# Kernel tuning notes

Measured on AMD Instinct MI355X. Metric: run time of the kernel, lower is better.

Reference implementation:

```python
import math
import jax
import jax.numpy as jnp
from jax import lax

D_MODEL = 2048
BATCH = 2
SEQ = 4096
DEPTH = 4

N_MIXERS = 2
N_CONV_LAYERS = (DEPTH + 1) // 2
N_NSA_LAYERS = DEPTH // 2
CONV_WIDTH = 3
NSA_HEADS = 16
NSA_HEAD_DIM = 128
NSA_KV_GROUPS = 4
NSA_HPG = NSA_HEADS // NSA_KV_GROUPS
NSA_Q_COLS = NSA_HEADS * NSA_HEAD_DIM
NSA_KV_COLS = NSA_KV_GROUPS * NSA_HEAD_DIM
NSA_N_KV = 6
NSA_GATE_COLS = 3 * NSA_HEADS
NSA_IN_COLS = NSA_Q_COLS + NSA_N_KV * NSA_KV_COLS + NSA_GATE_COLS
CMP_BLOCK = 32
CMP_STRIDE = 16
CMP_HIDDEN = 256
SEL_BLOCK = 64
SEL_TOPK = 16
WINDOW = 512
Q_BLOCK = 128
FORCE_SCORE = 1e4
NEG_INF = -1e30
REL_BUCKETS = 32
REL_MAX_DIST = 128
PEER_HEADS = 8
PEER_NKEYS = 128
PEER_EXPERTS = PEER_NKEYS ** 2
PEER_DKEY = 256
PEER_TOPK = 16
PEER_CHUNK = 128
NORM_EPS = 1e-6


def rmsnorm(x, g):
    xf = x.astype(jnp.float32)
    y = xf * lax.rsqrt(jnp.mean(xf * xf, axis=-1, keepdims=True) + NORM_EPS)
    return (y * g.astype(jnp.float32)).astype(x.dtype)


def masked_softmax(logits, valid):
    z = jnp.where(valid, logits.astype(jnp.float32), NEG_INF)
    return jax.nn.softmax(z, axis=-1) * valid


def t5_bucket(dist):
    n = jnp.maximum(dist, 0)
    max_exact = REL_BUCKETS // 2
    nf = jnp.maximum(n, 1).astype(jnp.float32)
    large = max_exact + (jnp.log(nf / max_exact) / math.log(REL_MAX_DIST / max_exact)
                         * (REL_BUCKETS - max_exact)).astype(jnp.int32)
    large = jnp.minimum(large, REL_BUCKETS - 1)
    return jnp.where(n < max_exact, n, large)


def shortconv_mixer(h, w_in, conv_k, w_out):
    D = h.shape[-1]
    b_gate, c_gate, u = jnp.split(h @ w_in, 3, axis=-1)
    z = c_gate * u
    zc = lax.conv_general_dilated(z, conv_k[:, None, :], window_strides=(1,),
                                  padding=[(CONV_WIDTH - 1, 0)],
                                  dimension_numbers=('NWC', 'WIO', 'NWC'),
                                  feature_group_count=D)
    return (b_gate * zc) @ w_out


def compress_blocks(tok, blk_idx, pos, w1, w2):
    B, G, _, dh = tok.shape
    blocks = tok[:, :, blk_idx] + pos
    flat = blocks.reshape(B, G, blk_idx.shape[0], CMP_BLOCK * dh)
    return jax.nn.gelu(flat @ w1) @ w2


def nsa_mixer(h, w_in, cmp_pos_k, cmp_pos_v, cmp_w1_k, cmp_w2_k, cmp_w1_v, cmp_w2_v, w_out, rel_bias):
    B, S, _ = h.shape
    G, R, dh = NSA_KV_GROUPS, NSA_HPG, NSA_HEAD_DIM
    n_c = (S - CMP_BLOCK) // CMP_STRIDE + 1
    n_sel = S // SEL_BLOCK
    k_top = min(SEL_TOPK, n_sel)
    nq = S // Q_BLOCK
    scale = dh ** -0.5

    proj = h @ w_in
    q = proj[..., :NSA_Q_COLS].reshape(B, S, G, R, dh).transpose(0, 2, 3, 1, 4)
    kv = proj[..., NSA_Q_COLS:NSA_Q_COLS + NSA_N_KV * NSA_KV_COLS]
    kv = kv.reshape(B, S, NSA_N_KV, G, dh).transpose(2, 0, 3, 1, 4)
    k_cmp_tok, v_cmp_tok, k_sel, v_sel, k_win, v_win = kv[0], kv[1], kv[2], kv[3], kv[4], kv[5]
    gate_logits = proj[..., NSA_Q_COLS + NSA_N_KV * NSA_KV_COLS:].astype(jnp.float32)
    gates = jax.nn.sigmoid(gate_logits).reshape(B, S, 3, G, R).transpose(2, 0, 3, 4, 1)[..., None]

    blk_idx = jnp.arange(n_c)[:, None] * CMP_STRIDE + jnp.arange(CMP_BLOCK)[None]
    k_c = compress_blocks(k_cmp_tok, blk_idx, cmp_pos_k, cmp_w1_k, cmp_w2_k)
    v_c = compress_blocks(v_cmp_tok, blk_idx, cmp_pos_v, cmp_w1_v, cmp_w2_v)
    c_start = jnp.arange(n_c) * CMP_STRIDE
    c_end = c_start + CMP_BLOCK - 1
    j_sel = jnp.arange(n_sel)
    overlap = ((c_start[:, None] < (j_sel[None] + 1) * SEL_BLOCK)
               & (j_sel[None] * SEL_BLOCK <= c_end[:, None])).astype(jnp.float32)

    k_blocks = k_sel.reshape(B, G, n_sel, SEL_BLOCK, dh)
    v_blocks = v_sel.reshape(B, G, n_sel, SEL_BLOCK, dh)
    kw_pad = jnp.pad(k_win, ((0, 0), (0, 0), (WINDOW, 0), (0, 0)))
    vw_pad = jnp.pad(v_win, ((0, 0), (0, 0), (WINDOW, 0), (0, 0)))
    b_ix = jnp.arange(B)[:, None, None, None]
    g_ix = jnp.arange(G)[None, :, None, None]
    rb_heads = rel_bias.reshape(REL_BUCKETS, G, R)

    def head_bias(dist):
        return jnp.moveaxis(rb_heads[t5_bucket(dist)], (2, 3), (0, 1))

    def block(args):
        q_blk, i = args
        t = i * Q_BLOCK + jnp.arange(Q_BLOCK)
        dist_c = t[:, None] - c_end[None]
        lc = jnp.einsum('bgrqd,bgcd->bgrqc', q_blk, k_c) * scale + head_bias(dist_c)
        p_c = masked_softmax(lc, dist_c >= 0)
        o_c = jnp.einsum('bgrqc,bgcd->bgrqd', p_c.astype(v_c.dtype), v_c)
        imp = jnp.einsum('bgrqc,cj->bgqj', p_c, overlap)
        cur = t // SEL_BLOCK
        forced = (j_sel[None] == 0) | (j_sel[None] == cur[:, None]) | (j_sel[None] == cur[:, None] - 1)
        causal_j = j_sel[None] * SEL_BLOCK <= t[:, None]
        score = jnp.where(forced, FORCE_SCORE, jnp.where(causal_j, imp, -1.0))
        _, sel = lax.top_k(score, k_top)
        kg = k_blocks[b_ix, g_ix, sel]
        vg = v_blocks[b_ix, g_ix, sel]
        pos_s = sel[..., None] * SEL_BLOCK + jnp.arange(SEL_BLOCK)
        dist_s = t[:, None, None] - pos_s
        bias_s = jnp.moveaxis(rb_heads[t5_bucket(dist_s), g_ix[..., None]], -1, 2)
        ls = jnp.einsum('bgrqd,bgqkld->bgrqkl', q_blk, kg) * scale + bias_s
        p_s = masked_softmax(ls.reshape(B, G, R, Q_BLOCK, k_top * SEL_BLOCK),
                             (dist_s >= 0).reshape(B, G, 1, Q_BLOCK, k_top * SEL_BLOCK))
        p_s = p_s.reshape(B, G, R, Q_BLOCK, k_top, SEL_BLOCK)
        o_s = jnp.einsum('bgrqkl,bgqkld->bgrqd', p_s.astype(vg.dtype), vg)
        kw = lax.dynamic_slice_in_dim(kw_pad, i * Q_BLOCK, Q_BLOCK + WINDOW, axis=2)
        vw = lax.dynamic_slice_in_dim(vw_pad, i * Q_BLOCK, Q_BLOCK + WINDOW, axis=2)
        pos_w = i * Q_BLOCK - WINDOW + jnp.arange(Q_BLOCK + WINDOW)
        dist_w = t[:, None] - pos_w[None]
        valid_w = (dist_w >= 0) & (dist_w < WINDOW) & (pos_w[None] >= 0)
        lw = jnp.einsum('bgrqd,bgkd->bgrqk', q_blk, kw) * scale + head_bias(dist_w)
        p_w = masked_softmax(lw, valid_w)
        o_w = jnp.einsum('bgrqk,bgkd->bgrqd', p_w.astype(vw.dtype), vw)
        return o_c, o_s, o_w

    q_blocks = jnp.moveaxis(q.reshape(B, G, R, nq, Q_BLOCK, dh), 3, 0)
    o_c, o_s, o_w = lax.map(block, (q_blocks, jnp.arange(nq)))

    def unblock(o):
        return jnp.moveaxis(o, 0, 3).reshape(B, G, R, S, dh)

    o = gates[0] * unblock(o_c) + gates[1] * unblock(o_s) + gates[2] * unblock(o_w)
    o = o.transpose(0, 3, 1, 2, 4).reshape(B, S, NSA_Q_COLS).astype(h.dtype)
    return o @ w_out


def peer_ffn(h, w_q, sub_keys, u_emb, v_emb):
    B, S, D = h.shape
    T = B * S
    xt = h.reshape(T, D)
    q = (xt @ w_q).reshape(T, PEER_HEADS, 2, PEER_DKEY // 2)
    s = jnp.einsum('thpd,hpnd->thpn', q, sub_keys).astype(jnp.float32)
    s1, i1 = lax.top_k(s[:, :, 0], PEER_TOPK)
    s2, i2 = lax.top_k(s[:, :, 1], PEER_TOPK)
    cand = (s1[..., :, None] + s2[..., None, :]).reshape(T, PEER_HEADS, PEER_TOPK * PEER_TOPK)
    cand_idx = (i1[..., :, None] * PEER_NKEYS + i2[..., None, :]).reshape(T, PEER_HEADS, PEER_TOPK * PEER_TOPK)
    top_s, top_pos = lax.top_k(cand, PEER_TOPK)
    idx = jnp.take_along_axis(cand_idx, top_pos, axis=-1).reshape(T, PEER_HEADS * PEER_TOPK)
    gate = jax.nn.softmax(top_s, axis=-1).reshape(T, PEER_HEADS * PEER_TOPK).astype(h.dtype)
    n_chunk = T // PEER_CHUNK

    def chunk(args):
        x_c, idx_c, g_c = args
        act = jax.nn.gelu(jnp.einsum('ckd,cd->ck', u_emb[idx_c], x_c))
        return jnp.einsum('ck,ckd->cd', g_c * act, v_emb[idx_c])

    out = lax.map(chunk, (xt.reshape(n_chunk, PEER_CHUNK, D),
                          idx.reshape(n_chunk, PEER_CHUNK, -1),
                          gate.reshape(n_chunk, PEER_CHUNK, -1)))
    return out.reshape(B, S, D)


def setup_inputs(seed: int = 0) -> dict:
    key = jax.random.key(seed)
    ks = jax.random.split(key, 22)
    D = D_MODEL
    dh = NSA_HEAD_DIM

    def nrm(k, shape, scale):
        return jax.random.normal(k, shape, jnp.float32) * scale

    return {
        'x': nrm(ks[0], (BATCH, SEQ, D), 1.0),
        'rel_bias': nrm(ks[1], (REL_BUCKETS, NSA_HEADS), 0.5),
        'mix_norm': 1.0 + nrm(ks[2], (DEPTH, D), 0.01),
        'ffn_norm': 1.0 + nrm(ks[3], (DEPTH, D), 0.01),
        'final_norm': 1.0 + nrm(ks[4], (D,), 0.01),
        'conv_w_in': nrm(ks[5], (N_CONV_LAYERS, D, 3 * D), D ** -0.5),
        'conv_kernel': nrm(ks[6], (N_CONV_LAYERS, CONV_WIDTH, D), CONV_WIDTH ** -0.5),
        'conv_w_out': nrm(ks[7], (N_CONV_LAYERS, D, D), D ** -0.5),
        'nsa_w_in': nrm(ks[8], (N_NSA_LAYERS, D, NSA_IN_COLS), D ** -0.5),
        'nsa_cmp_pos_k': nrm(ks[9], (N_NSA_LAYERS, CMP_BLOCK, dh), 0.02),
        'nsa_cmp_pos_v': nrm(ks[10], (N_NSA_LAYERS, CMP_BLOCK, dh), 0.02),
        'nsa_cmp_w1_k': nrm(ks[11], (N_NSA_LAYERS, CMP_BLOCK * dh, CMP_HIDDEN), (CMP_BLOCK * dh) ** -0.5),
        'nsa_cmp_w2_k': nrm(ks[12], (N_NSA_LAYERS, CMP_HIDDEN, dh), CMP_HIDDEN ** -0.5),
# ... rest of the reference not shown
```

## Files before the change

### kernel.hip

```cpp
#include <hip/hip_runtime.h>
#include <cstdio>
#include <cstdint>

#ifndef MK_N_LAUNCHES
#define MK_N_LAUNCHES 1
#endif

#ifndef PROBE_MASK
#define PROBE_MASK 0
#endif
#ifndef PROBE_TSKIP
#define PROBE_TSKIP 0
#endif
#define PROBE_U ((PROBE_MASK >> 14) & 1)
#define PROBE_V ((PROBE_MASK >> 15) & 1)
#define PROBE_UF ((PROBE_MASK >> 16) & 1)
#define PROBE_VF ((PROBE_MASK >> 17) & 1)
#define PROBE_UC ((PROBE_MASK >> 18) & 1)
#define LAS __attribute__((address_space(3)))
#define GAS __attribute__((address_space(1)))
typedef unsigned short bf16_t;
typedef short bf16x8 __attribute__((ext_vector_type(8)));
typedef short s16x4 __attribute__((ext_vector_type(4)));
typedef short v4i16_t __attribute__((ext_vector_type(4)));
// ... 507 lines not shown
    }
#undef TR_DECODE
    const size_t gt = (size_t)F.vcu * 512 + F.tid, NGT = (size_t)F.G * 512;
    for (size_t ch = gt; ch < (size_t)DEPTH * DM * DM / 8; ch += 2 * NGT) {
        f32x4 v[2][2]; float gk[2];
#pragma unroll
        for (int q = 0; q < 2; ++q) { const size_t e = (ch + q * NGT) * 8; const int i = (int)(e / ((size_t)DM * DM)), k = (int)((e / DM) % DM); gk[q] = a.ffn_norm[i * DM + k];
            v[q][0] = *(const f32x4*)(a.peer_w_q + e); v[q][1] = *(const f32x4*)(a.peer_w_q + e + 4); }
#pragma unroll
        for (int q = 0; q < 2; ++q) { const size_t e = (ch + q * NGT) * 8; const f32x4 v0 = v[q][0] * gk[q], v1 = v[q][1] * gk[q];
            u32x4 o; o.x = cvtpk(v0[0], v0[1]); o.y = cvtpk(v0[2], v0[3]); o.z = cvtpk(v1[0], v1[1]); o.w = cvtpk(v1[2], v1[3]);
            *(u32x4*)((bf16_t*)(ws + WS_WQN) + e) = o; }
    }
    for (size_t ch = gt; ch < (size_t)DEPTH * 2048 * 256 / 8; ch += NGT) {
        const size_t e = ch * 8; const int col = (int)(e & 255), row = (int)((e >> 8) & 2047), i = (int)(e >> 19);
        const int p = (row >> 7) & 1; u32x4 o = (u32x4){0u, 0u, 0u, 0u};
        if ((col >> 7) == p) { const float* src = a.peer_sub_keys + ((size_t)i * 2048 + row) * 128 + (col & 127);
            const f32x4 v0 = *(const f32x4*)src, v1 = *(const f32x4*)(src + 4);
            o.x = cvtpk(v0[0], v0[1]); o.y = cvtpk(v0[2], v0[3]); o.z = cvtpk(v1[0], v1[1]); o.w = cvtpk(v1[2], v1[3]); }
        *(u32x4*)((bf16_t*)(ws + WS_KEYSPAD) + e) = o;
    }
    convert_expert_rows(a, ws, F.lane, 0, 2 * NEXP, gw, NGW, ((PROBE_MASK >> 12) & 1) ? 2 : 1);
    for (int m = gw; m < T; m += NGW) {
        const float* xr = a.x + (size_t)m * DM; bf16_t* hb = (bf16_t*)(ws + WS_HB) + (size_t)m * DM; float s = 0.f;
#pragma unroll
        for (int j = 0; j < 4; ++j) { const int e0 = 512 * j + 8 * F.lane; const f32x4 v0 = *(const f32x4*)(xr + e0), v1 = *(const f32x4*)(xr + e0 + 4);
            s += (v0[0] * v0[0] + v0[1] * v0[1]) + (v0[2] * v0[2] + v0[3] * v0[3]) + (v1[0] * v1[0] + v1[1] * v1[1]) + (v1[2] * v1[2] + v1[3] * v1[3]);
            u32x4 o; o.x = cvtpk(v0[0], v0[1]); o.y = cvtpk(v0[2], v0[3]); o.z = cvtpk(v1[0], v1[1]); o.w = cvtpk(v1[2], v1[3]); *(u32x4*)(hb + e0) = o; }
        s = wave_sum(s);
        if (F.lane < 32) ((float*)(ws + WS_SSQ))[(size_t)m * 32 + F.lane] = F.lane == 0 ? s : 0.f;
    }
}

template <class Sched>
__device__ __forceinline__ void fill_rstd(const Frame& F, const Sched& S, const float* ssq) {
    LAS float* rs = (LAS float*)(F.lds + RS_OFF);
    pg8::Unit u;
    for (int i = 0; S.next(i, u); ++i) {
        if (F.tid < 256) { const f32x4* p = (const f32x4*)(ssq + ((size_t)u.pm * 256 + F.tid) * 32); float s = 0.f;
#pragma unroll
            for (int k = 0; k < 8; ++k) { const f32x4 v = p[k]; s += (v[0] + v[1]) + (v[2] + v[3]); }
            rs[i * 256 + F.tid] = rsqrtf(s * (1.0f / DM) + EPS); }
    }
    __syncthreads();
}

__device__ __forceinline__ void conv_gate_phase(const Frame& F, const bf16_t* Bg, const bf16_t* Z, const float* ck, bf16_t* Y) {
    const int gt = F.vcu * 512 + F.tid, NGT = F.G * 512;
    for (int it = gt; it < (T / 16) * 256; it += NGT) {
        const int c8 = (it & 255) * 8, r0 = (it >> 8) * 16, s0 = r0 & (SEQ - 1);
        float k0[8], k1[8], k2[8];
        *(f32x4*)k0 = *(const f32x4*)(ck + c8); *(f32x4*)(k0 + 4) = *(const f32x4*)(ck + c8 + 4);
        *(f32x4*)k1 = *(const f32x4*)(ck + DM + c8); *(f32x4*)(k1 + 4) = *(const f32x4*)(ck + DM + c8 + 4);
        *(f32x4*)k2 = *(const f32x4*)(ck + 2 * DM + c8); *(f32x4*)(k2 + 4) = *(const f32x4*)(ck + 2 * DM + c8 + 4);
        u32x4 z1 = (u32x4){0u, 0u, 0u, 0u}, z2 = z1;
        if (s0 >= 1) z1 = *(const u32x4*)(Z + (size_t)(r0 - 1) * DM + c8);
        if (s0 >= 2) z2 = *(const u32x4*)(Z + (size_t)(r0 - 2) * DM + c8);
#pragma unroll
        for (int h = 0; h < 2; ++h) {
            u32x4 zz[8], bb[8];
#pragma unroll
            for (int i = 0; i < 8; ++i) { zz[i] = *(const u32x4*)(Z + (size_t)(r0 + 8 * h + i) * DM + c8); bb[i] = *(const u32x4*)(Bg + (size_t)(r0 + 8 * h + i) * DM + c8); }
#pragma unroll
            for (int i = 0; i < 8; ++i) {
                const u32x4 z0 = zz[i], bg = bb[i]; u32x4 o;
#pragma unroll
                for (int j = 0; j < 4; ++j) {
                    const float lo = bf_lo(bg[j]) * (k0[2 * j] * bf_lo(z2[j]) + k1[2 * j] * bf_lo(z1[j]) + k2[2 * j] * bf_lo(z0[j]));
                    const float hi = bf_hi(bg[j]) * (k0[2 * j + 1] * bf_hi(z2[j]) + k1[2 * j + 1] * bf_hi(z1[j]) + k2[2 * j + 1] * bf_hi(z0[j]));
                    o[j] = cvtpk(lo, hi);
                }
                *(u32x4*)(Y + (size_t)(r0 + 8 * h + i) * DM + c8) = o;
                z2 = z1; z1 = z0;
            }
        }
    }
}

__device__ __forceinline__ void cmp_finalize_phase(const Frame& F, const bf16_t* slab, const float* bias1p  , const float* w2k, const float* w2v, bf16_t* KC, bf16_t* VC) {
    LAS float* bpart = (LAS float*)(F.lds);
    LAS unsigned char* hid = F.lds + 8192;
    const int w = F.wave;
    for (int it = F.vcu; it < 256; it += F.G) {
        int ln = F.lane; asm volatile("" : "+v"(ln));
        const int kv = it >> 7, row0 = (it & 127) * 16;
        __syncthreads();
        u32x2 hv[2][8];
#pragma unroll
        for (int rr = 0; rr < 2; ++rr)
#pragma unroll
            for (int ks = 0; ks < 8; ++ks) hv[rr][ks] = *(const u32x2*)(slab + ((size_t)(ks * 2 + kv) * 2048 + row0 + 2 * w + rr) * 256 + 4 * ln);
        { f32x4 bs = (f32x4){0.f, 0.f, 0.f, 0.f};
#pragma unroll
          for (int c = 0; c < 8; ++c) bs += *(const f32x4*)(bias1p + ((size_t)kv * 64 + 8 * w + c) * 256 + 4 * ln);
          *(LAS f32x4*)(bpart + w * 256 + 4 * ln) = bs; }
        const float* w2 = (kv ? w2v : w2k) + 16 * w + (ln & 15) + (size_t)(8 * (ln >> 4)) * 128;
        float wf[8][8];
#pragma unroll
        for (int s_ = 0; s_ < 8; ++s_)
#pragma unroll
            for (int j = 0; j < 8; ++j) wf[s_][j] = w2[(size_t)(32 * s_ + j) * 128];
        __syncthreads();
        f32x4 bias = (f32x4){0.f, 0.f, 0.f, 0.f};
#pragma unroll
        for (int c = 0; c < 8; ++c) bias += *(const LAS f32x4*)(bpart + c * 256 + 4 * ln);
#pragma unroll
        for (int rr = 0; rr < 2; ++rr) {
            f32x4 h = bias;
#pragma unroll
            for (int ks = 0; ks < 8; ++ks) { h[0] += bf_lo(hv[rr][ks].x); h[1] += bf_hi(hv[rr][ks].x); h[2] += bf_lo(hv[rr][ks].y); h[3] += bf_hi(hv[rr][ks].y); }
            u32x2 o; o.x = cvtpk(gelu_tanh(h[0]), gelu_tanh(h[1])); o.y = cvtpk(gelu_tanh(h[2]), gelu_tanh(h[3]));
            *(LAS u32x2*)(hid + (2 * w + rr) * 528 + 8 * ln) = o;
        }
        __syncthreads();
        f32x4 acc = (f32x4){0.f, 0.f, 0.f, 0.f};
        const int fr = ln & 15, fq = ln >> 4;
#pragma unroll
        for (int s_ = 0; s_ < 8; ++s_) {
            const bf16x8 hf = *(const LAS bf16x8*)(hid + fr * 528 + 64 * s_ + 16 * fq);
            u32x4 wp; wp.x = cvtpk(wf[s_][0], wf[s_][1]); wp.y = cvtpk(wf[s_][2], wf[s_][3]); wp.z = cvtpk(wf[s_][4], wf[s_][5]); wp.w = cvtpk(wf[s_][6], wf[s_][7]);
            acc = __builtin_amdgcn_mfma_f32_16x16x32_bf16(__builtin_bit_cast(bf16x8, wp), hf, acc, 0, 0, 0);
        }
        const int row = row0 + fr;
        u32x2 o; o.x = cvtpk(acc[0], acc[1]); o.y = cvtpk(acc[2], acc[3]);
        if ((row & 255) == 255) o = (u32x2){0u, 0u};
        *(u32x2*)((kv ? VC : KC) + (size_t)row * 128 + 16 * w + 4 * fq) = o;
    }
}

namespace att {
constexpr int KS0 = 0  , VS0 = 32768  , STG = 81920, STGW = 32 * 272, IMPA = STG, IMPC = STG + 16384  , MASK = STG + 8 * STGW, LUT = MASK + 512;
static_assert(LUT + 2048 <= RING_BYTES && IMPC + 16384 <= MASK, "attention LDS");
constexpr float NEG = -1e30f, DEFER_THR = 8.0f;
__device__ __forceinline__ unsigned off_a(unsigned row, unsigned ch) { return 2048u * (row >> 3) + 512u * (ch >> 2) + 64u * (row & 7u) + 16u * ((ch & 3u) ^ ((row >> 2) & 3u)); }
__device__ __forceinline__ s16x4 vtr(const LAS unsigned char* p) { return __builtin_bit_cast(s16x4, __builtin_amdgcn_ds_read_tr16_b64_v4i16((LAS v4i16_t*)p)); }
__device__ __forceinline__ int t5_bucket(int d) {
    if (d < 16) return d;
    int b = 16;
    b += d >= 19; b += d >= 21; b += d >= 24; b += d >= 27; b += d >= 31; b += d >= 35; b += d >= 40; b += d >= 46; b += d >= 52; b += d >= 59; b += d >= 67; b += d >= 77; b += d >= 87; b += d >= 99; b += d >= 113;
    return b;
}
__device__ __forceinline__ unsigned dma_src_off(unsigned s) {
    const unsigned rhi = s >> 7, chi = (s >> 5) & 3u, rlo = (s >> 2) & 7u, cx = s & 3u, row = (rhi << 3) | rlo, x = ((row >> 2) & 3u), ch = (chi << 2) | (cx ^ x);
    return row * 256u + ch * 16u;
}
template <bool WITHV> __device__ __forceinline__ void tile_dma(LAS unsigned char* lds, int ks, int vs, const bf16_t* kb, const bf16_t* vb, const unsigned (&goff)[2], int w) {
#pragma unroll
    for (int i = 0; i < 2; ++i) {
        __builtin_amdgcn_global_load_lds((const unsigned*)((const char*)kb + goff[i]), (LAS unsigned*)(lds + KS0 + ks * 16384 + (8 * i + w) * 1024), 16, 0, 0);
        if (WITHV) __builtin_amdgcn_global_load_lds((const unsigned*)((const char*)vb + goff[i]), (LAS unsigned*)(lds + VS0 + vs * 16384 + (8 * i + w) * 1024), 16, 0, 0);
    }
}
#define ATT_WAITBAR() asm volatile("s_waitcnt vmcnt(0) lgkmcnt(0)\n\ts_barrier" ::: "memory")
__device__ __forceinline__ void qk_tiles(f32x16& s0, f32x16& s1, const LAS unsigned char* lds, const bf16x8 (&qf)[8], int lane, float init = 0.f) {
    const unsigned r32 = lane & 31, hh = lane >> 5;
    const unsigned b0 = 2048u * (r32 >> 3) + 64u * (r32 & 7u) + 16u * ((0u + hh) ^ ((r32 >> 2) & 3u)), b1 = 2048u * (r32 >> 3) + 64u * (r32 & 7u) + 16u * ((2u + hh) ^ ((r32 >> 2) & 3u));
    bf16x8 k0[8], k1[8];
#pragma unroll
    for (int ks = 0; ks < 8; ++ks) k0[ks] = *(const LAS bf16x8*)(lds + ((ks & 1) ? b1 : b0) + 512u * (ks >> 1));
#pragma unroll
    for (int ks = 0; ks < 4; ++ks) k1[ks] = *(const LAS bf16x8*)(lds + ((ks & 1) ? b1 : b0) + 8192u + 512u * (ks >> 1));
    __builtin_amdgcn_sched_barrier(0);
#pragma unroll
    for (int i = 0; i < 16; ++i) { s0[i] = init; s1[i] = init; }
#pragma unroll
    for (int ks = 0; ks < 8; ++ks) s0 = __builtin_amdgcn_mfma_f32_32x32x16_bf16(k0[ks], qf[ks], s0, 0, 0, 0);
    __builtin_amdgcn_sched_barrier(0);
#pragma unroll
    for (int ks = 4; ks < 8; ++ks) k1[ks] = *(const LAS bf16x8*)(lds + ((ks & 1) ? b1 : b0) + 8192u + 512u * (ks >> 1));
#pragma unroll
    for (int ks = 0; ks < 8; ++ks) s1 = __builtin_amdgcn_mfma_f32_32x32x16_bf16(k1[ks], qf[ks], s1, 0, 0, 0);
    __builtin_amdgcn_sched_barrier(0);
}
__device__ __forceinline__ bf16x8 pack8(const f32x16& p, int s) {
    u32x4 w; w.x = cvtpk(p[8 * s + 0], p[8 * s + 1]); w.y = cvtpk(p[8 * s + 2], p[8 * s + 3]); w.z = cvtpk(p[8 * s + 4], p[8 * s + 5]); w.w = cvtpk(p[8 * s + 6], p[8 * s + 7]);
    return __builtin_bit_cast(bf16x8, w);
}
__device__ __forceinline__ void pack_p(bf16x8 (&pf)[4], const f32x16& p0, const f32x16& p1) {
#pragma unroll
    for (int c = 0; c < 4; ++c) pf[c] = pack8((c >> 1) ? p1 : p0, c & 1);
}
__device__ __forceinline__ void pv_mma(f32x16 (&O)[4], const LAS unsigned char* vt, const bf16x8 (&pf)[4], int lane) {
    const unsigned hh = lane >> 5, blk = (lane >> 4) & 1, q = (lane & 15) >> 2, p = lane & 3;
    const unsigned bv0 = 64u * (4u * hh + q) + 16u * ((2u * blk + (p >> 1)) ^ ((0u + hh) & 3u)) + 8u * (p & 1u);
    const unsigned bv1 = 64u * (4u * hh + q) + 16u * ((2u * blk + (p >> 1)) ^ ((2u + hh) & 3u)) + 8u * (p & 1u);
#pragma unroll
    for (int h2 = 0; h2 < 2; ++h2) {
        bf16x8 va[2][4];
#pragma unroll
        for (int c = 0; c < 2; ++c)
#pragma unroll
            for (int dt = 0; dt < 4; ++dt) { const s16x4 lo = vtr(vt + bv0 + 2048u * (2 * (c + 2 * h2)) + 512u * dt), hi = vtr(vt + bv1 + 2048u * (2 * (c + 2 * h2) + 1) + 512u * dt); va[c][dt] = __builtin_shufflevector(lo, hi, 0, 1, 2, 3, 4, 5, 6, 7); }
        __builtin_amdgcn_sched_barrier(0);
#pragma unroll
        for (int c = 0; c < 2; ++c)
#pragma unroll
            for (int dt = 0; dt < 4; ++dt) O[dt] = __builtin_amdgcn_mfma_f32_32x32x16_bf16(va[c][dt], pf[c + 2 * h2], O[dt], 0, 0, 0);
        __builtin_amdgcn_sched_barrier(0);
    }
}
__device__ __forceinline__ float xmax32(float v) { auto rr = __builtin_amdgcn_permlane32_swap(__float_as_uint(v), __float_as_uint(v), false, false); return __builtin_fmaxf(__uint_as_float(rr[0]), __uint_as_float(rr[1])); }
__device__ __forceinline__ float xsum32(float v) { auto rr = __builtin_amdgcn_permlane32_swap(__float_as_uint(v), __float_as_uint(v), false, false); return __uint_as_float(rr[0]) + __uint_as_float(rr[1]); }
__device__ __forceinline__ int crow(int reg, int hh) { return (reg & 3) + 8 * (reg >> 2) + 4 * hh; }

template <int BR> __device__ __forceinline__ void tile_fix(f32x16& s, int pos0, int tq, int hh, bool near, bool masked, bool lanesel, const LAS float* lut) {
    if (near || masked) {
        constexpr int STEP = BR == 0 ? 16 : 1;
        int d0 = tq - (BR == 0 ? 16 * pos0 + 31 : pos0) - STEP * 4 * hh;
        asm volatile("" : "+v"(d0));
#pragma unroll
        for (int i = 0; i < 16; ++i) {
            const int dist = d0 - STEP * ((i & 3) + 8 * (i >> 2));
            bool ok = dist >= 0; if (BR == 2) ok = ok && dist < 512; if (BR == 1) ok = ok && lanesel;
            float v = s[i];
            if (near) { const int dc = dist < 0 ? 0 : (dist > 127 ? 127 : dist); v += lut[dc]; }
            s[i] = ok ? v : NEG;
        }
    }
}

template <int BR> __device__ __forceinline__ void online_front(f32x16 (&O)[4], float& m, float& l, bf16x8 (&pf)[4], const LAS unsigned char* kt, const bf16x8 (&qf)[8], int lane, int pos0, int tq, bool near, bool masked, bool lanesel, const LAS float* lut) {
    const int hh = lane >> 5;
    const bool fresh = m <= -1e20f;
    const float ref = lanesel ? (fresh ? 0.f : m) : 1e30f;
    f32x16 s0, s1; qk_tiles(s0, s1, kt, qf, lane, -ref);
    tile_fix<BR>(s0, pos0, tq, hh, near, masked, true, lut); tile_fix<BR>(s1, pos0 + 32, tq, hh, near, masked, true, lut);
    float mx = NEG;
#pragma unroll
    for (int i = 0; i < 16; ++i) { mx = __builtin_fmaxf(mx, s0[i]); mx = __builtin_fmaxf(mx, s1[i]); }
    mx = lanesel ? mx : NEG;
    mx = xmax32(mx);
    const bool grow = fresh ? (mx > -1e20f) : (mx > DEFER_THR);
    if (__any(grow)) {
        const float shift = grow ? mx : 0.f, alpha = fresh ? 1.0f : __builtin_amdgcn_exp2f(-shift);
        m = grow ? ref + mx : m; l *= alpha;
#pragma unroll
        for (int dt = 0; dt < 4; ++dt)
#pragma unroll
            for (int i = 0; i < 16; ++i) O[dt][i] *= alpha;
#pragma unroll
        for (int i = 0; i < 16; ++i) { s0[i] -= shift; s1[i] -= shift; }
    }
    float ps = 0.f;
#pragma unroll
    for (int i = 0; i < 16; ++i) { s0[i] = __builtin_amdgcn_exp2f(s0[i]); s1[i] = __builtin_amdgcn_exp2f(s1[i]); ps += s0[i] + s1[i]; }
    l += ps;
    pack_p(pf, s0, s1);
}

__device__ __forceinline__ unsigned stg_off(int row, int dt, int rg, int hh) { return (unsigned)row * 272u + (unsigned)((4 * dt + rg) * 16) + 8u * hh; }
template <bool ACCUM> __device__ __forceinline__ void stage_out(LAS unsigned char* stg, const f32x16 (&O)[4], float scale, int lane) {
    const int row = lane & 31, hh = lane >> 5;
#pragma unroll
    for (int dt = 0; dt < 4; ++dt)
#pragma unroll
        for (int rg = 0; rg < 4; ++rg) {
            LAS u32x2* p = (LAS u32x2*)(stg + stg_off(row, dt, rg, hh));
            float a0 = O[dt][4 * rg] * scale, a1 = O[dt][4 * rg + 1] * scale, a2 = O[dt][4 * rg + 2] * scale, a3 = O[dt][4 * rg + 3] * scale;
            if (ACCUM) { const u32x2 old = *p; a0 += bf_lo(old.x); a1 += bf_hi(old.x); a2 += bf_lo(old.y); a3 += bf_hi(old.y); }
            u32x2 w; w.x = cvtpk(a0, a1); w.y = cvtpk(a2, a3); *p = w;
        }
}

template <int SKIP> __device__ __forceinline__ void attn_phase(const Frame& F, const bf16_t* Q, const bf16_t* KV, const bf16_t* KC, const bf16_t* VC, const float* gates, const float* rel_bias, bf16_t* Oout) {
    LAS unsigned char* lds = F.lds;
    const int tid = F.tid, lane = F.lane, w = F.wave, hh = lane >> 5, qrow = lane & 31, ql = qrow >> 2, r = qrow & 3;
    LAS float* impA = (LAS float*)(lds + IMPA); LAS float* impC = (LAS float*)(lds + IMPC);
    LAS unsigned char* maskb = lds + MASK; LAS float* lutall = (LAS float*)(lds + LUT);
    LAS unsigned char* stg = lds + STG + w * STGW;
#define SEC_BEGIN ln = lane; asm volatile("" : "+v"(ln)); td = w * 64 + ln
    const int nun = F.G == 256 ? 2 : (512 - (int)blockIdx.x + F.G - 1) / F.G;
    for (int ui = 0; ui < nun; ++ui) {
        const int unit = F.G == 256 ? ((int)(blockIdx.x & 7) * 64 + (ui == 0 ? 63 - (int)(blockIdx.x >> 3) : (int)(blockIdx.x >> 3))) : (int)blockIdx.x + ui * F.G;
        int ln, td;
        const int bg = unit >> 6, qi = unit & 63, b = bg >> 2, g = bg & 3, t0 = qi * 64;
        const int tq = t0 + 8 * w + ql; const size_t trow = (size_t)b * SEQ + tq; const int head = g * 4 + r;
        const bf16_t* kcb = KC + (size_t)bg * 256 * 128; const bf16_t* vcb = VC + (size_t)bg * 256 * 128;
        const bf16_t* ksb = KV + (size_t)((2 * 2 + b) * 4 + g) * 4096 * 128; const bf16_t* vsb = KV + (size_t)((3 * 2 + b) * 4 + g) * 4096 * 128;
        const bf16_t* kwb = KV + (size_t)((4 * 2 + b) * 4 + g) * 4096 * 128; const bf16_t* vwb = KV + (size_t)((5 * 2 + b) * 4 + g) * 4096 * 128;
        __syncthreads();
        SEC_BEGIN;
        unsigned goff[2];
#pragma unroll
        for (int i = 0; i < 2; ++i) goff[i] = dma_src_off((unsigned)((8 * i + w) * 64 + ln));
        int st = 0;
        tile_dma<false>(lds, st, st, kcb, nullptr, goff, w);
        { const int rr = td >> 7, d = td & 127; const int hd = g * 4 + rr; lutall[td] = (rel_bias[t5_bucket(d) * 16 + hd] - rel_bias[31 * 16 + hd]) * LOG2E; }
        for (int i = td; i < 8192; i += 512) ((LAS float*)(lds + IMPA))[i] = 0.f;
        const LAS float* lut = lutall + r * 128;
        bf16x8 qf[8];
#pragma unroll
        for (int ks = 0; ks < 8; ++ks) qf[ks] = *(const bf16x8*)(Q + trow * DM + head * 128 + 16 * ks + 8 * hh);
        const float g0 = gates[trow * 48 + head], g1 = gates[trow * 48 + 16 + head], g2 = gates[trow * 48 + 32 + head];
        const int tq_lo = t0 + 8 * w, tq_hi = tq_lo + 7;
        const int nbc = (4 * qi + 2) / 64 + 1;
        float m = NEG, l = 0.f;
        for (int jb = 0; jb < nbc; ++jb) {
            ATT_WAITBAR();
            if (jb + 1 < nbc) tile_dma<false>(lds, st ^ 1, st ^ 1, kcb + (size_t)(jb + 1) * 64 * 128, nullptr, goff, w);
            else tile_dma<true>(lds, st ^ 1, st ^ 1, kcb, vcb, goff, w);
            const LAS unsigned char* sl = lds + KS0 + st * 16384; const LAS unsigned char* vl = lds + VS0 + st * 16384; (void)vl; st ^= 1;
            const int c0 = 64 * jb;
            if (!(SKIP & 4) && 16 * c0 + 31 <= tq_hi) {
                f32x16 s0, s1; qk_tiles(s0, s1, sl, qf, ln);
                const bool near0 = tq_lo - (16 * (c0 + 31) + 31) < 113, near1 = tq_lo - (16 * (c0 + 63) + 31) < 113;
                const bool mk0 = 16 * (c0 + 31) + 31 > tq_lo, mk1 = 16 * (c0 + 63) + 31 > tq_lo;
                tile_fix<0>(s0, c0, tq, hh, near0, mk0, true, lut); tile_fix<0>(s1, c0 + 32, tq, hh, near1, mk1, true, lut);
                float mx = NEG;
#pragma unroll
                for (int i = 0; i < 16; ++i) { mx = __builtin_fmaxf(mx, s0[i]); mx = __builtin_fmaxf(mx, s1[i]); }
                mx = xmax32(mx);
                const float mn = __builtin_fmaxf(m, mx), alpha = __builtin_amdgcn_exp2f(m - mn); m = mn;
                const float mu = __builtin_fmaxf(mn, -1e20f);
                float ps = 0.f;
#pragma unroll
                for (int i = 0; i < 16; ++i) { ps += __builtin_amdgcn_exp2f(s0[i] - mu); ps += __builtin_amdgcn_exp2f(s1[i] - mu); }
                l = l * alpha + ps;
            }
        }
        l = xsum32(l);
        const float invl = l > 0.f ? 1.0f / l : 0.f;
        f32x16 O[4];
#pragma unroll
        for (int dt = 0; dt < 4; ++dt)
#pragma unroll
            for (int i = 0; i < 16; ++i) O[dt][i] = 0.f;
        SEC_BEGIN;
        for (int jb = 0; jb < nbc; ++jb) {
            ATT_WAITBAR();
            if (jb + 1 < nbc) tile_dma<true>(lds, st ^ 1, st ^ 1, kcb + (size_t)(jb + 1) * 64 * 128, vcb + (size_t)(jb + 1) * 64 * 128, goff, w);
            else tile_dma<true>(lds, st ^ 1, st ^ 1, ksb, vsb, goff, w);
            const LAS unsigned char* sl = lds + KS0 + st * 16384; const LAS unsigned char* vl = lds + VS0 + st * 16384; st ^= 1;
            const int c0 = 64 * jb;
            if (!(SKIP & 4) && 16 * c0 + 31 <= tq_hi) {
                f32x16 s0, s1; qk_tiles(s0, s1, sl, qf, ln);
                const bool near0 = tq_lo - (16 * (c0 + 31) + 31) < 113, near1 = tq_lo - (16 * (c0 + 63) + 31) < 113;
                const bool mk0 = 16 * (c0 + 31) + 31 > tq_lo, mk1 = 16 * (c0 + 63) + 31 > tq_lo;
                tile_fix<0>(s0, c0, tq, hh, near0, mk0, true, lut); tile_fix<0>(s1, c0 + 32, tq, hh, near1, mk1, true, lut);
                const float mu = __builtin_fmaxf(m, -1e20f);
#pragma unroll
                for (int i = 0; i < 16; ++i) { s0[i] = __builtin_amdgcn_exp2f(s0[i] - mu) * invl; s1[i] = __builtin_amdgcn_exp2f(s1[i] - mu) * invl; }
#pragma unroll
                for (int kt = 0; kt < 2; ++kt)
#pragma unroll
                    for (int rg = 0; rg < 4; ++rg) {
                        const f32x16& p = kt ? s1 : s0;
                        float gs = (p[4 * rg] + p[4 * rg + 1]) + (p[4 * rg + 2] + p[4 * rg + 3]); float cy = p[4 * rg + 3];
                        gs += __shfl_xor(gs, 1); gs += __shfl_xor(gs, 2); cy += __shfl_xor(cy, 1); cy += __shfl_xor(cy, 2);
                        const int j = 16 * jb + 8 * kt + 2 * rg + hh;
                        if (r == 0) { impA[(8 * w + ql) * 64 + j] = gs; if (j + 1 < 64) impC[(8 * w + ql) * 64 + j + 1] = cy; }
                    }
                { bf16x8 pfc[4]; pack_p(pfc, s0, s1); pv_mma(O, vl, pfc, ln); }
            }
        }
        __syncthreads();
        SEC_BEGIN;
        {
            for (int i = td; i < 4096; i += 512) { const int j = i & 63;
                const bool forced = (j == 0) || (j == qi) || (j == qi - 1); const float imp = impA[i] + impC[i];
                impA[i] = forced ? 1e4f : (j <= qi ? imp : -1.0f); }
            __syncthreads();
            const int q = td >> 3, part = td & 7; unsigned bits = 0u;
            f32x4 rowv[16];
#pragma unroll
            for (int c = 0; c < 16; ++c) rowv[c] = *(const LAS f32x4*)(impA + q * 64 + 4 * c);
#pragma unroll
            for (int jj = 0; jj < 8; ++jj) { const int j = part * 8 + jj; const float sj = impA[q * 64 + j]; int gt = 0, eq = 0;
#pragma unroll
                for (int c = 0; c < 16; ++c)
#pragma unroll
                    for (int x = 0; x < 4; ++x) { const float s2 = rowv[c][x]; gt += s2 > sj ? 1 : 0; eq += s2 == sj ? 1 : 0; }
                bool sel = gt + eq <= 16;
                if (!sel && gt < 16 && j <= qi) {
                    int rank = gt;
#pragma nounroll
                    for (int j2 = 0; j2 < j; ++j2) rank += impA[q * 64 + j2] == sj ? 1 : 0;
                    sel = rank < 16; }
                bits |= ((sel && j <= qi) ? 1u : 0u) << jj; }
            maskb[q * 8 + part] = (unsigned char)bits;
            __syncthreads();
        }
        stage_out<false>(stg, O, g0, ln);
        const unsigned long long causal_mask = qi >= 63 ? ~0ull : ((2ull << qi) - 1ull);
        const unsigned long long mymask = *(const LAS unsigned long long*)(maskb + (8 * w + ql) * 8) & causal_mask;
        unsigned long long uni = *(const LAS unsigned long long*)(maskb + (ln & 63) * 8) & causal_mask;
#pragma unroll
        for (int o = 1; o < 64; o <<= 1) { const unsigned lo = __shfl_xor((unsigned)uni, o), hi = __shfl_xor((unsigned)(uni >> 32), o); uni |= ((unsigned long long)hi << 32) | lo; }
        unsigned long long wuni = mymask;
#pragma unroll
        for (int o = 4; o < 32; o <<= 1) { const unsigned lo = __shfl_xor((unsigned)wuni, o), hi = __shfl_xor((unsigned)(wuni >> 32), o); wuni |= ((unsigned long long)hi << 32) | lo; }
        uni = ((unsigned long long)__builtin_amdgcn_readfirstlane((unsigned)(uni >> 32)) << 32) | (unsigned)__builtin_amdgcn_readfirstlane((unsigned)uni);
        wuni = ((unsigned long long)__builtin_amdgcn_readfirstlane((unsigned)(wuni >> 32)) << 32) | (unsigned)__builtin_amdgcn_readfirstlane((unsigned)wuni);
        const int jlo = qi >= 8 ? qi - 8 : 0;
#define ATT_STEP(BR_, need_, pos0_, near_, masked_, lanesel_) do { \
            const LAS unsigned char* kt_ = lds + KS0 + kc * 16384; const LAS unsigned char* vt_ = lds + VS0 + vc * 16384; \
            int lq = ln; asm volatile("" : "+v"(lq));     \
            if (!late_c) { if (need_) { bf16x8 pf_[4]; online_front<BR_>(O, m, l, pf_, kt_, qf, lq, pos0_, tq, near_, masked_, lanesel_, lut); pv_mma(O, vt_, pf_, lq); } } \
            else { if (pend) pv_mma(O, lds + VS0 + vprev * 16384, pfl, lq); \
                   if (need_) online_front<BR_>(O, m, l, pfl, kt_, qf, lq, pos0_, tq, near_, masked_, lanesel_, lut); \
                   pend = (need_); vprev = vc; } \
            kc ^= 1; vc = vc == 2 ? 0 : vc + 1; } while (0)
#define ATT_FLUSH() do { if (late_c && pend) { int lq = ln; asm volatile("" : "+v"(lq)); pv_mma(O, lds + VS0 + vprev * 16384, pfl, lq); } pend = false; } while (0)
#define ATT_SELWIN(LATE_) do { constexpr bool late_c = LATE_; \
        int kc = st, vc = st; \
        bf16x8 pfl[4]; bool pend = false; int vprev = 0; \
        SEC_BEGIN; \
        { \
            m = NEG; l = 0.f; \
_Pragma("unroll") \
            for (int dt = 0; dt < 4; ++dt) \
_Pragma("unroll") \
                for (int i = 0; i < 16; ++i) O[dt][i] = 0.f; \
            unsigned long long rem = uni; \
            int j = __builtin_ctzll(rem); rem &= rem - 1; \
            for (;;) { \
                ATT_WAITBAR(); \
                const int jn = rem ? __builtin_ctzll(rem) : -1; \
                const int kn = kc ^ 1, vn = vc == 2 ? 0 : vc + 1; \
                if (jn >= 0) { rem &= rem - 1; tile_dma<true>(lds, kn, vn, ksb + (size_t)jn * 64 * 128, vsb + (size_t)jn * 64 * 128, goff, w); } \
                else tile_dma<true>(lds, kn, vn, kwb + (size_t)jlo * 64 * 128, vwb + (size_t)jlo * 64 * 128, goff, w); \
                const bool need = !(SKIP & 1) && ((wuni >> j) & 1ull); const bool lanesel = (mymask >> j) & 1ull; \
                ATT_STEP(1, need, 64 * j, j >= qi - 2, j == qi, lanesel); \
                if (jn < 0) break; \
                j = jn; \
            } \
            ATT_FLUSH(); \
            l = xsum32(l); \
            stage_out<true>(stg, O, l > 0.f ? g1 / l : 0.f, ln); \
        } \
        SEC_BEGIN; \
        { \
            m = NEG; l = 0.f; \
_Pragma("unroll") \
            for (int dt = 0; dt < 4; ++dt) \
_Pragma("unroll") \
                for (int i = 0; i < 16; ++i) O[dt][i] = 0.f; \
            for (int j = jlo; j <= qi; ++j) { \
                ATT_WAITBAR(); \
                const int kn = kc ^ 1, vn = vc == 2 ? 0 : vc + 1; \
                if (j + 1 <= qi) tile_dma<true>(lds, kn, vn, kwb + (size_t)(j + 1) * 64 * 128, vwb + (size_t)(j + 1) * 64 * 128, goff, w); \
                const bool masked = (j == qi) || (j == qi - 8); const bool need = !(SKIP & 2); \
                ATT_STEP(2, need, 64 * j, j >= qi - 2, masked, true); \
            } \
            ATT_FLUSH(); \
            l = xsum32(l); \
            stage_out<true>(stg, O, l > 0.f ? g2 / l : 0.f, ln); \
        } \
        } while (0)
        if (w >= 4) ATT_SELWIN(true); else ATT_SELWIN(false);
#undef ATT_SELWIN
#undef ATT_STEP
#undef ATT_FLUSH
        SEC_BEGIN;
        LDS_WAIT(); asm volatile("" ::: "memory");
#pragma unroll
        for (int i = 0; i < 8; ++i) {
            const int idx = ln + 64 * i, row = idx >> 4, ch = idx & 15;
            const u32x4 v = *(const LAS u32x4*)(stg + row * 272 + ch * 16);
            const int rql = row >> 2, rr = row & 3;
            *(u32x4*)(Oout + ((size_t)b * SEQ + t0 + 8 * w + rql) * DM + (g * 4 + rr) * 128 + ch * 8) = v;
        }
    }
}
#undef SEC_BEGIN
}


__device__ __forceinline__ void xcd_align(unsigned* cnt, unsigned nloc, int wave, int lane) {
    asm volatile("" ::: "memory"); __builtin_amdgcn_s_barrier(); asm volatile("" ::: "memory");
    if (wave == 0) {
        if (lane == 0) { (void)__hip_atomic_fetch_add(cnt, 1u, RLX_AGENT); }
        unsigned sp = 0u;
        while ((unsigned)__builtin_amdgcn_readfirstlane((int)__hip_atomic_load(cnt, RLX_AGENT)) < nloc) { __builtin_amdgcn_s_sleep(1); if (++sp > 40000u) break; }
    }
    asm volatile("" ::: "memory"); __builtin_amdgcn_s_barrier(); asm volatile("" ::: "memory");
}
namespace peer {
constexpr int LISTS = 0, IDXO = 90112, GATEO = 106496, SUO = 122880;
constexpr int XQO = 0, KEYO = 65536, HISTO = 81920, SXO = 86016;
static_assert(SUO + 16384 <= RING_BYTES && SXO + 256 + 2048 <= IDXO, "PEER tail LDS map");
__device__ __forceinline__ unsigned ford(float f) { const unsigned u = __float_as_uint(f); return (u & 0x80000000u) ? ~u : (u | 0x80000000u); }
__device__ __forceinline__ float finv(unsigned k) { return __uint_as_float((k & 0x80000000u) ? (k & 0x7fffffffu) : ~k); }
#define INS16(L, x) do { unsigned _x = (x); _Pragma("unroll") for (int _s = 0; _s < 16; ++_s) { const unsigned _h = L[_s] > _x ? L[_s] : _x; _x = L[_s] > _x ? _x : L[_s]; L[_s] = _h; } } while (0)

template <int TSKIP> __device__ __forceinline__ void tail_phase(const Frame& F, const Args& a, int layer, const bf16_t* SC, const float* H, const float* ssq, float* Ho, bf16_t* Hb, float* ssqo, float* outp, const unsigned char* Ub, const unsigned char* Vb, const float* Usc, const float* Vsc, unsigned* align_cnt, unsigned nloc) {
    LAS unsigned char* lds = F.lds; const int w = F.wave;
    LAS float* sc = (LAS float*)lds; LAS unsigned* lists = (LAS unsigned*)(lds + LISTS); LAS int* idxs = (LAS int*)(lds + IDXO); LAS float* gts = (LAS float*)(lds + GATEO); LAS float* sus = (LAS float*)(lds + SUO);
    const float* gain = a.ffn_norm + (size_t)layer * DM;
    for (int tile = blockIdx.x; tile < T / 32; tile += F.G) {
        const int t0 = tile * 32;
        int lane = F.lane; asm volatile("" : "+v"(lane)); const int tid = w * 64 + lane;
        unsigned L[16];
#pragma unroll
        for (int s = 0; s < 16; ++s) L[s] = 0u;
#define TK_CE(a_, b_) do { const unsigned h_ = (a_) > (b_) ? (a_) : (b_); (b_) = (a_) > (b_) ? (b_) : (a_); (a_) = h_; } while (0)
#define TK_SCAN() do { _Pragma("unroll") for (int g = 0; g < ((TSKIP & 4) ? 0 : 8); ++g) { unsigned K_[16]; \
            _Pragma("unroll") for (int i = 0; i < 8; ++i) { const unsigned dw = scw[tid * 65 + 8 * g + i]; \
                K_[2 * i] = (ford(bf_lo(dw)) & ~0x7Fu) | (unsigned)(127 - (16 * g + 2 * i)); K_[2 * i + 1] = (ford(bf_hi(dw)) & ~0x7Fu) | (unsigned)(127 - (16 * g + 2 * i + 1)); } \
            SORT_NET \
            _Pragma("unroll") for (int i = 0; i < 16; ++i) L[i] = L[i] > K_[15 - i] ? L[i] : K_[15 - i]; \
            BITONIC_NET } } while (0)
#define SORT_NET TK_CE(K_[0], K_[1]); TK_CE(K_[2], K_[3]); TK_CE(K_[4], K_[5]); TK_CE(K_[6], K_[7]); TK_CE(K_[8], K_[9]); TK_CE(K_[10], K_[11]); TK_CE(K_[12], K_[13]); TK_CE(K_[14], K_[15]); TK_CE(K_[0], K_[2]); TK_CE(K_[1], K_[3]); TK_CE(K_[4], K_[6]); TK_CE(K_[5], K_[7]); TK_CE(K_[8], K_[10]); TK_CE(K_[9], K_[11]); TK_CE(K_[12], K_[14]); TK_CE(K_[13], K_[15]); TK_CE(K_[1], K_[2]); TK_CE(K_[5], K_[6]); TK_CE(K_[9], K_[10]); TK_CE(K_[13], K_[14]); TK_CE(K_[0], K_[4]); TK_CE(K_[1], K_[5]); TK_CE(K_[2], K_[6]); TK_CE(K_[3], K_[7]); TK_CE(K_[8], K_[12]); TK_CE(K_[9], K_[13]); TK_CE(K_[10], K_[14]); TK_CE(K_[11], K_[15]); TK_CE(K_[2], K_[4]); TK_CE(K_[3], K_[5]); TK_CE(K_[10], K_[12]); TK_CE(K_[11], K_[13]); TK_CE(K_[1], K_[2]); TK_CE(K_[3], K_[4]); TK_CE(K_[5], K_[6]); TK_CE(K_[9], K_[10]); TK_CE(K_[11], K_[12]); TK_CE(K_[13], K_[14]); TK_CE(K_[0], K_[8]); TK_CE(K_[1], K_[9]); TK_CE(K_[2], K_[10]); TK_CE(K_[3], K_[11]); TK_CE(K_[4], K_[12]); TK_CE(K_[5], K_[13]); TK_CE(K_[6], K_[14]); TK_CE(K_[7], K_[15]); TK_CE(K_[4], K_[8]); TK_CE(K_[5], K_[9]); TK_CE(K_[6], K_[10]); TK_CE(K_[7], K_[11]); TK_CE(K_[2], K_[4]); TK_CE(K_[3], K_[5]); TK_CE(K_[6], K_[8]); TK_CE(K_[7], K_[9]); TK_CE(K_[10], K_[12]); TK_CE(K_[11], K_[13]); TK_CE(K_[1], K_[2]); TK_CE(K_[3], K_[4]); TK_CE(K_[5], K_[6]); TK_CE(K_[7], K_[8]); TK_CE(K_[9], K_[10]); TK_CE(K_[11], K_[12]); TK_CE(K_[13], K_[14]);
#define BITONIC_NET TK_CE(L[0], L[8]); TK_CE(L[1], L[9]); TK_CE(L[2], L[10]); TK_CE(L[3], L[11]); TK_CE(L[4], L[12]); TK_CE(L[5], L[13]); TK_CE(L[6], L[14]); TK_CE(L[7], L[15]); TK_CE(L[0], L[4]); TK_CE(L[1], L[5]); TK_CE(L[2], L[6]); TK_CE(L[3], L[7]); TK_CE(L[8], L[12]); TK_CE(L[9], L[13]); TK_CE(L[10], L[14]); TK_CE(L[11], L[15]); TK_CE(L[0], L[2]); TK_CE(L[1], L[3]); TK_CE(L[4], L[6]); TK_CE(L[5], L[7]); TK_CE(L[8], L[10]); TK_CE(L[9], L[11]); TK_CE(L[12], L[14]); TK_CE(L[13], L[15]); TK_CE(L[0], L[1]); TK_CE(L[2], L[3]); TK_CE(L[4], L[5]); TK_CE(L[6], L[7]); TK_CE(L[8], L[9]); TK_CE(L[10], L[11]); TK_CE(L[12], L[13]); TK_CE(L[14], L[15]);
        {
            LAS unsigned* scw = (LAS unsigned*)lds;
            u32x4 scv[16];
#pragma unroll
            for (int k = 0; k < 16; ++k) { const int f = tid + 512 * k, tok = f >> 8, hp = (f >> 4) & 15, q = f & 15; scv[k] = *(const u32x4*)(SC + (size_t)(t0 + tok) * DM + hp * 128 + 8 * q); }
            __syncthreads();
#pragma unroll
            for (int k = 0; k < 16; ++k) { const int f = tid + 512 * k, tok = f >> 8, hp = (f >> 4) & 15, q = f & 15; LAS unsigned* d = scw + (tok * 16 + hp) * 65 + 4 * q; d[0] = scv[k][0]; d[1] = scv[k][1]; d[2] = scv[k][2]; d[3] = scv[k][3]; }
            __syncthreads();
            TK_SCAN();
        }
#undef SORT_NET
#undef BITONIC_NET
#undef TK_CE
#undef TK_SCAN
        __syncthreads();
#pragma unroll
        for (int s = 0; s < 16; ++s) lists[tid * 17 + s] = L[s];
        __syncthreads();
        if (tid < 256 && !(TSKIP & 16)) {
            const int tok = tid >> 3, h = tid & 7; const int ta = (tok * 16 + h * 2) * 17, tb = ta + 17;
            float s1[16], s2[16];
#pragma unroll
            for (int s = 0; s < 16; ++s) { s1[s] = finv(lists[ta + s] & ~0x7Fu); s2[s] = finv(lists[tb + s] & ~0x7Fu); }
            unsigned C[16];
#pragma unroll
            for (int s = 0; s < 16; ++s) C[s] = 0u;
#pragma unroll
            for (int x = 0; x < 16; ++x)
// ... 375 lines not shown
```

Before: 3.185 ms.

## Replace rank-count top-k with sorting-network selection; simplify online softmax max tracking

The top-16 block selection previously had 512 threads each compute ranks by comparing against all 64 scores. It now has a single wavefront build order-preserving uint keys with the index packed into the low bits, sort 16-key groups with a sorting network, and merge them into a running top-16 with bitonic merges. The online softmax no longer pre-subtracts the reference max through the MFMA accumulator init. It tracks an absolute running max and subtracts it inside the exp2 argument. Tie handling changes slightly because the low 6 mantissa bits are overwritten by the index, and only one wave works during selection while the others idle.

```diff
diff --git a/kernel.hip b/kernel.hip
--- a/kernel.hip
+++ b/kernel.hip
@@ -683,7 +683,7 @@
     }
 }
 #define ATT_WAITBAR() asm volatile("s_waitcnt vmcnt(0) lgkmcnt(0)\n\ts_barrier" ::: "memory")
-__device__ __forceinline__ void qk_tiles(f32x16& s0, f32x16& s1, const LAS unsigned char* lds, const bf16x8 (&qf)[8], int lane, float init = 0.f) {
+__device__ __forceinline__ void qk_tiles(f32x16& s0, f32x16& s1, const LAS unsigned char* lds, const bf16x8 (&qf)[8], int lane) {
     const unsigned r32 = lane & 31, hh = lane >> 5;
     const unsigned b0 = 2048u * (r32 >> 3) + 64u * (r32 & 7u) + 16u * ((0u + hh) ^ ((r32 >> 2) & 3u)), b1 = 2048u * (r32 >> 3) + 64u * (r32 & 7u) + 16u * ((2u + hh) ^ ((r32 >> 2) & 3u));
     bf16x8 k0[8], k1[8];
@@ -693,7 +693,7 @@
     for (int ks = 0; ks < 4; ++ks) k1[ks] = *(const LAS bf16x8*)(lds + ((ks & 1) ? b1 : b0) + 8192u + 512u * (ks >> 1));
     __builtin_amdgcn_sched_barrier(0);
 #pragma unroll
-    for (int i = 0; i < 16; ++i) { s0[i] = init; s1[i] = init; }
+    for (int i = 0; i < 16; ++i) { s0[i] = 0.f; s1[i] = 0.f; }
 #pragma unroll
     for (int ks = 0; ks < 8; ++ks) s0 = __builtin_amdgcn_mfma_f32_32x32x16_bf16(k0[ks], qf[ks], s0, 0, 0, 0);
     __builtin_amdgcn_sched_barrier(0);
@@ -752,29 +752,25 @@
 
 template <int BR> __device__ __forceinline__ void online_front(f32x16 (&O)[4], float& m, float& l, bf16x8 (&pf)[4], const LAS unsigned char* kt, const bf16x8 (&qf)[8], int lane, int pos0, int tq, bool near, bool masked, bool lanesel, const LAS float* lut) {
     const int hh = lane >> 5;
-    const bool fresh = m <= -1e20f;
-    const float ref = lanesel ? (fresh ? 0.f : m) : 1e30f;
-    f32x16 s0, s1; qk_tiles(s0, s1, kt, qf, lane, -ref);
+    f32x16 s0, s1; qk_tiles(s0, s1, kt, qf, lane);
     tile_fix<BR>(s0, pos0, tq, hh, near, masked, true, lut); tile_fix<BR>(s1, pos0 + 32, tq, hh, near, masked, true, lut);
     float mx = NEG;
 #pragma unroll
     for (int i = 0; i < 16; ++i) { mx = __builtin_fmaxf(mx, s0[i]); mx = __builtin_fmaxf(mx, s1[i]); }
     mx = lanesel ? mx : NEG;
     mx = xmax32(mx);
-    const bool grow = fresh ? (mx > -1e20f) : (mx > DEFER_THR);
+    const bool grow = mx > m + DEFER_THR;
     if (__any(grow)) {
-        const float shift = grow ? mx : 0.f, alpha = fresh ? 1.0f : __builtin_amdgcn_exp2f(-shift);
-        m = grow ? ref + mx : m; l *= alpha;
+        const float mn = grow ? mx : m, alpha = __builtin_amdgcn_exp2f(m - mn); m = mn; l *= alpha;
 #pragma unroll
         for (int dt = 0; dt < 4; ++dt)
 #pragma unroll
             for (int i = 0; i < 16; ++i) O[dt][i] *= alpha;
-#pragma unroll
-        for (int i = 0; i < 16; ++i) { s0[i] -= shift; s1[i] -= shift; }
-    }
+    }
+    const float mu = lanesel ? __builtin_fmaxf(m, -1e20f) : 1e30f;
     float ps = 0.f;
 #pragma unroll
-    for (int i = 0; i < 16; ++i) { s0[i] = __builtin_amdgcn_exp2f(s0[i]); s1[i] = __builtin_amdgcn_exp2f(s1[i]); ps += s0[i] + s1[i]; }
+    for (int i = 0; i < 16; ++i) { s0[i] = __builtin_amdgcn_exp2f(s0[i] - mu); s1[i] = __builtin_amdgcn_exp2f(s1[i] - mu); ps += s0[i] + s1[i]; }
     l += ps;
     pack_p(pf, s0, s1);
 }
@@ -891,24 +887,27 @@
                 const bool forced = (j == 0) || (j == qi) || (j == qi - 1); const float imp = impA[i] + impC[i];
                 impA[i] = forced ? 1e4f : (j <= qi ? imp : -1.0f); }
             __syncthreads();
-            const int q = td >> 3, part = td & 7; unsigned bits = 0u;
-            f32x4 rowv[16];
-#pragma unroll
-            for (int c = 0; c < 16; ++c) rowv[c] = *(const LAS f32x4*)(impA + q * 64 + 4 * c);
-#pragma unroll
-            for (int jj = 0; jj < 8; ++jj) { const int j = part * 8 + jj; const float sj = impA[q * 64 + j]; int gt = 0, eq = 0;
-#pragma unroll
-                for (int c = 0; c < 16; ++c)
-#pragma unroll
-                    for (int x = 0; x < 4; ++x) { const float s2 = rowv[c][x]; gt += s2 > sj ? 1 : 0; eq += s2 == sj ? 1 : 0; }
-                bool sel = gt + eq <= 16;
-                if (!sel && gt < 16 && j <= qi) {
-                    int rank = gt;
-#pragma nounroll
-                    for (int j2 = 0; j2 < j; ++j2) rank += impA[q * 64 + j2] == sj ? 1 : 0;
-                    sel = rank < 16; }
-                bits |= ((sel && j <= qi) ? 1u : 0u) << jj; }
-            maskb[q * 8 + part] = (unsigned char)bits;
+            if (w == 0) {
+                const int q = ln; unsigned L[16];
+#pragma unroll
+                for (int s_ = 0; s_ < 16; ++s_) L[s_] = 0u;
+#define TK_CE(a_, b_) do { const unsigned h_ = (a_) > (b_) ? (a_) : (b_); (b_) = (a_) > (b_) ? (b_) : (a_); (a_) = h_; } while (0)
+#pragma unroll
+                for (int g_ = 0; g_ < 4; ++g_) { unsigned K_[16];
+#pragma unroll
+                    for (int c = 0; c < 4; ++c) { const f32x4 v = *(const LAS f32x4*)(impA + q * 64 + 16 * g_ + 4 * c);
+#pragma unroll
+                        for (int x = 0; x < 4; ++x) { const unsigned u_ = __float_as_uint(v[x]); const unsigned o_ = (u_ & 0x80000000u) ? ~u_ : (u_ | 0x80000000u); K_[4 * c + x] = (o_ & ~0x3Fu) | (unsigned)(63 - (16 * g_ + 4 * c + x)); } }
+                    TK_CE(K_[0], K_[1]); TK_CE(K_[2], K_[3]); TK_CE(K_[4], K_[5]); TK_CE(K_[6], K_[7]); TK_CE(K_[8], K_[9]); TK_CE(K_[10], K_[11]); TK_CE(K_[12], K_[13]); TK_CE(K_[14], K_[15]); TK_CE(K_[0], K_[2]); TK_CE(K_[1], K_[3]); TK_CE(K_[4], K_[6]); TK_CE(K_[5], K_[7]); TK_CE(K_[8], K_[10]); TK_CE(K_[9], K_[11]); TK_CE(K_[12], K_[14]); TK_CE(K_[13], K_[15]); TK_CE(K_[1], K_[2]); TK_CE(K_[5], K_[6]); TK_CE(K_[9], K_[10]); TK_CE(K_[13], K_[14]); TK_CE(K_[0], K_[4]); TK_CE(K_[1], K_[5]); TK_CE(K_[2], K_[6]); TK_CE(K_[3], K_[7]); TK_CE(K_[8], K_[12]); TK_CE(K_[9], K_[13]); TK_CE(K_[10], K_[14]); TK_CE(K_[11], K_[15]); TK_CE(K_[2], K_[4]); TK_CE(K_[3], K_[5]); TK_CE(K_[10], K_[12]); TK_CE(K_[11], K_[13]); TK_CE(K_[1], K_[2]); TK_CE(K_[3], K_[4]); TK_CE(K_[5], K_[6]); TK_CE(K_[9], K_[10]); TK_CE(K_[11], K_[12]); TK_CE(K_[13], K_[14]); TK_CE(K_[0], K_[8]); TK_CE(K_[1], K_[9]); TK_CE(K_[2], K_[10]); TK_CE(K_[3], K_[11]); TK_CE(K_[4], K_[12]); TK_CE(K_[5], K_[13]); TK_CE(K_[6], K_[14]); TK_CE(K_[7], K_[15]); TK_CE(K_[4], K_[8]); TK_CE(K_[5], K_[9]); TK_CE(K_[6], K_[10]); TK_CE(K_[7], K_[11]); TK_CE(K_[2], K_[4]); TK_CE(K_[3], K_[5]); TK_CE(K_[6], K_[8]); TK_CE(K_[7], K_[9]); TK_CE(K_[10], K_[12]); TK_CE(K_[11], K_[13]); TK_CE(K_[1], K_[2]); TK_CE(K_[3], K_[4]); TK_CE(K_[5], K_[6]); TK_CE(K_[7], K_[8]); TK_CE(K_[9], K_[10]); TK_CE(K_[11], K_[12]); TK_CE(K_[13], K_[14]);
+#pragma unroll
+                    for (int i = 0; i < 16; ++i) L[i] = L[i] > K_[15 - i] ? L[i] : K_[15 - i];
+                    TK_CE(L[0], L[8]); TK_CE(L[1], L[9]); TK_CE(L[2], L[10]); TK_CE(L[3], L[11]); TK_CE(L[4], L[12]); TK_CE(L[5], L[13]); TK_CE(L[6], L[14]); TK_CE(L[7], L[15]); TK_CE(L[0], L[4]); TK_CE(L[1], L[5]); TK_CE(L[2], L[6]); TK_CE(L[3], L[7]); TK_CE(L[8], L[12]); TK_CE(L[9], L[13]); TK_CE(L[10], L[14]); TK_CE(L[11], L[15]); TK_CE(L[0], L[2]); TK_CE(L[1], L[3]); TK_CE(L[4], L[6]); TK_CE(L[5], L[7]); TK_CE(L[8], L[10]); TK_CE(L[9], L[11]); TK_CE(L[12], L[14]); TK_CE(L[13], L[15]); TK_CE(L[0], L[1]); TK_CE(L[2], L[3]); TK_CE(L[4], L[5]); TK_CE(L[6], L[7]); TK_CE(L[8], L[9]); TK_CE(L[10], L[11]); TK_CE(L[12], L[13]); TK_CE(L[14], L[15]); }
+#undef TK_CE
+                unsigned long long bits = 0ull;
+#pragma unroll
+                for (int s_ = 0; s_ < 16; ++s_) bits |= 1ull << (63u - (L[s_] & 63u));
+                *(LAS unsigned long long*)(maskb + q * 8) = bits;
+            }
             __syncthreads();
         }
         stage_out<false>(stg, O, g0, ln);
```

Measured after the change: 3.169 ms. Within noise of the previous version (-0.5%).
